# Performance work log

Measured on AMD Instinct MI355X. Metric: run time of the kernel, lower is better.

## Reference

```python
import math
import jax, jax.numpy as jnp
from jax import lax
import numpy as np

D_MODEL = 1024
BATCH = 4
SEQ = 8192
DEPTH = 2

CTX_LEN = 256
GRID_W = 64
N_EVEN = (DEPTH + 1) // 2
N_ODD = DEPTH // 2
NORM_EPS = 1e-6
ROPE_THETA = 10000.0
ROPE_DIM = 64
NEG_INF = -1e30

DA_HEADS = 4
DA_QK_DIM = 64
DA_V_DIM = 2 * DA_QK_DIM
DA_QK_W = DA_HEADS * 2 * DA_QK_DIM
WA_Q_HEADS = 8
WA_KV_HEADS = 2
WA_GROUP = WA_Q_HEADS // WA_KV_HEADS
WA_HEAD_DIM = 64
WINDOW = 128
BLOCK = 128

EVEN_WIDTHS = (DA_QK_W, DA_QK_W, DA_HEADS * DA_V_DIM, WA_Q_HEADS * WA_HEAD_DIM,
               WA_KV_HEADS * WA_HEAD_DIM, WA_KV_HEADS * WA_HEAD_DIM)
EVEN_IN = sum(EVEN_WIDTHS)
EVEN_SPLITS = tuple(int(v) for v in np.cumsum(EVEN_WIDTHS)[:-1])
EVEN_MIX = DA_HEADS * DA_V_DIM + WA_Q_HEADS * WA_HEAD_DIM

GLA_HEADS = 4
GLA_K_DIM = 64
GLA_V_DIM = 128
GLA_GATE_RANK = 16
GLA_GATE_NORM = 16.0
GLA_CHUNK = 64
LRU_WIDTH = 512
LRU_BLOCKS = 8
LRU_CONV = 4
CONV_LEFT = (LRU_CONV - 1) // 2
LRU_C = 8.0

ODD_WIDTHS = (GLA_HEADS * GLA_K_DIM, GLA_HEADS * GLA_K_DIM, GLA_HEADS * GLA_V_DIM,
              GLA_HEADS * GLA_V_DIM, 2 * GLA_GATE_RANK, LRU_WIDTH, LRU_WIDTH)
ODD_IN = sum(ODD_WIDTHS)
ODD_SPLITS = tuple(int(v) for v in np.cumsum(ODD_WIDTHS)[:-1])
ODD_MIX = GLA_HEADS * GLA_V_DIM + LRU_WIDTH

D_FF = ((8 * D_MODEL + 3 * 256 - 1) // (3 * 256)) * 256


def rms_norm(x, g):
    xf = x.astype(jnp.float32)
    y = xf * lax.rsqrt(jnp.mean(xf * xf, axis=-1, keepdims=True) + NORM_EPS)
    return (y * g.astype(jnp.float32)).astype(x.dtype)


def head_rms(x):
    xf = x.astype(jnp.float32)
    return xf * lax.rsqrt(jnp.mean(xf * xf, axis=-1, keepdims=True) + NORM_EPS)


def modulate(h, shift, scale):
    return h * (1 + scale) + shift


def swiglu(h, w_in, w_out):
    gate, up = jnp.split(h @ w_in, 2, axis=-1)
    return (jax.nn.silu(gate) * up) @ w_out


def rope_tables(n_tokens):
    n_rows = n_tokens // GRID_W
    row = jnp.broadcast_to(jnp.arange(n_rows)[:, None], (n_rows, GRID_W)).reshape(-1)
    col = jnp.broadcast_to(jnp.arange(GRID_W)[None, :], (n_rows, GRID_W)).reshape(-1)
    axis_dim = ROPE_DIM // 2
    inv_freq = ROPE_THETA ** (-jnp.arange(0, axis_dim, 2, dtype=jnp.float32) / axis_dim)
    ang_r = row.astype(jnp.float32)[:, None] * inv_freq
    ang_c = col.astype(jnp.float32)[:, None] * inv_freq
    return (jnp.cos(ang_r), jnp.sin(ang_r), jnp.cos(ang_c), jnp.sin(ang_c))


def _rot_half(x, cos, sin):
    x1, x2 = jnp.split(x, 2, axis=-1)
    return jnp.concatenate([x1 * cos - x2 * sin, x1 * sin + x2 * cos], axis=-1)


def apply_axial_rope(x, tables):
    shape = (1, x.shape[1]) + (1,) * (x.ndim - 3) + (-1,)
    cos_r, sin_r, cos_c, sin_c = (t.reshape(shape) for t in tables)
    xf = x.astype(jnp.float32)
    half = x.shape[-1] // 2
    out = jnp.concatenate([_rot_half(xf[..., :half], cos_r, sin_r),
                           _rot_half(xf[..., half:], cos_c, sin_c)], axis=-1)
    return out.astype(x.dtype)


def diff_attn_core(q, k, v, lam):
    s = jnp.einsum('bqhmd,bkhmd->bhmqk', q, k).astype(jnp.float32) * (DA_QK_DIM ** -0.5)
    p = jax.nn.softmax(s, axis=-1)
    w = p[:, :, 0] - lam * p[:, :, 1]
    return jnp.einsum('bhqk,bkhd->bqhd', w.astype(v.dtype), v)


def diff_head_out(o, lam_init):
    y = head_rms(o) * (1.0 - lam_init)
    return y.reshape(o.shape[0], o.shape[1], -1).astype(o.dtype)


def gqa_scores(q, k):
    return jnp.einsum('bqhgd,bkhd->bhgqk', q, k).astype(jnp.float32) * (WA_HEAD_DIM ** -0.5)


def gqa_values(p, v):
    return jnp.einsum('bhgqk,bkhd->bqhgd', p.astype(v.dtype), v)


def sink_softmax(scores, sink):
    s_sink = jnp.broadcast_to(sink[None, :, :, None, None], scores[0].shape[:-1] + (1,))
    p = jax.nn.softmax(jnp.concatenate([s_sink] + scores, axis=-1), axis=-1)
    bounds = [1]
    for s in scores:
        bounds.append(bounds[-1] + s.shape[-1])
    return [p[..., bounds[i]:bounds[i + 1]] for i in range(len(scores))]


def window_gqa(q, k, v, kc, vc, sink):
    B, L = q.shape[0], q.shape[1]
    nb = L // BLOCK

    def band(t):
        tp = jnp.pad(t, ((0, 0), (BLOCK, BLOCK)) + ((0, 0),) * (t.ndim - 2))
        tp = tp.reshape((B, nb + 2, BLOCK) + t.shape[2:])
        win = jnp.concatenate([tp[:, :-2], tp[:, 1:-1], tp[:, 2:]], axis=2)
        return win.swapaxes(0, 1)

    q_blocks = q.reshape((B, nb, BLOCK) + q.shape[2:]).swapaxes(0, 1)
    offs_q = jnp.arange(BLOCK)
    offs_k = jnp.arange(3 * BLOCK) - BLOCK
    rel_ok = jnp.abs(offs_k[None, :] - offs_q[:, None]) <= WINDOW

    def one_block(args):
        qq, kk, vv, bi = args
        kpos = bi * BLOCK + offs_k
        valid = rel_ok & ((kpos >= 0) & (kpos < L))[None, :]
        s_win = jnp.where(valid, gqa_scores(qq, kk), NEG_INF)
        p_ctx, p_win = sink_softmax([gqa_scores(qq, kc), s_win], sink)
        return gqa_values(p_ctx, vc) + gqa_values(p_win, vv)

    out = lax.map(one_block, (q_blocks, band(k), band(v), jnp.arange(nb)))
    return out.swapaxes(0, 1).reshape(B, L, -1)


def ctx_gqa(qc, kc, vc, sink):
    (p,) = sink_softmax([gqa_scores(qc, kc)], sink)
    o = gqa_values(p, vc)
    return o.reshape(o.shape[0], o.shape[1], -1)


def _split_even(p):
    B, T = p.shape[0], p.shape[1]
    qa, ka, va, qb, kb, vb = jnp.split(p, EVEN_SPLITS, axis=-1)
    return (qa.reshape(B, T, DA_HEADS, 2, DA_QK_DIM), ka.reshape(B, T, DA_HEADS, 2, DA_QK_DIM),
            va.reshape(B, T, DA_HEADS, DA_V_DIM),
            qb.reshape(B, T, WA_KV_HEADS, WA_GROUP, WA_HEAD_DIM),
            kb.reshape(B, T, WA_KV_HEADS, WA_HEAD_DIM), vb.reshape(B, T, WA_KV_HEADS, WA_HEAD_DIM))


def even_mixer(hc, hl, w_in, w_out, lam_vec, sink, lam_init, rope, need_ctx):
    B, L = hl.shape[0], hl.shape[1]
    qa_c, ka_c, va_c, qb_c, kb_c, vb_c = _split_even(hc @ w_in)
    qa_l, ka_l, va_l, qb_l, kb_l, vb_l = _split_even(hl @ w_in)
    qa_l, ka_l, qb_l, kb_l = (apply_axial_rope(t, rope) for t in (qa_l, ka_l, qb_l, kb_l))
    lv = lam_vec.astype(jnp.float32)
    lam = jnp.exp(jnp.sum(lv[0] * lv[1])) - jnp.exp(jnp.sum(lv[2] * lv[3])) + lam_init
    sink_g = sink.astype(jnp.float32).reshape(WA_KV_HEADS, WA_GROUP)

    k_all = jnp.concatenate([ka_c, ka_l], axis=1)
    v_all = jnp.concatenate([va_c, va_l], axis=1)
    nb = L // BLOCK
    qa_blocks = qa_l.reshape((B, nb, BLOCK) + qa_l.shape[2:]).swapaxes(0, 1)
    a_l = lax.map(lambda qq: diff_attn_core(qq, k_all, v_all, lam), qa_blocks)
    a_l = diff_head_out(a_l.swapaxes(0, 1).reshape(B, L, DA_HEADS, DA_V_DIM), lam_init)
    b_l = window_gqa(qb_l, kb_l, vb_l, kb_c, vb_c, sink_g)
    y_l = jnp.concatenate([a_l, b_l], axis=-1) @ w_out
    y_c = None
    if need_ctx:
        a_c = diff_head_out(diff_attn_core(qa_c, ka_c, va_c, lam), lam_init)
        b_c = ctx_gqa(qb_c, kb_c, vb_c, sink_g)
        y_c = jnp.concatenate([a_c, b_c], axis=-1) @ w_out
    return y_c, y_l


def gla_chunked(q, k, v, log_a, S0):
    B, T, H = q.shape[0], q.shape[1], q.shape[2]
    C = GLA_CHUNK
    n = T // C

    def to_chunks(t):
        return t.reshape(B, n, C, H, t.shape[-1]).transpose(1, 0, 3, 2, 4)

    causal = jnp.tril(jnp.ones((C, C), dtype=bool))[:, :, None]

    def step(S, inp):
        qc, kc, vc, gc = inp
        b = jnp.cumsum(gc, axis=2)
        b_last = b[:, :, -1]
        o_inter = jnp.einsum('bhcd,bhde->bhce', qc * jnp.exp(b), S)
        diff = jnp.where(causal, b[:, :, :, None, :] - b[:, :, None, :, :], -jnp.inf)
        A = jnp.einsum('bhid,bhjd,bhijd->bhij', qc, kc, jnp.exp(diff))
        o = o_inter + jnp.einsum('bhij,bhje->bhie', A, vc)
        S_new = jnp.exp(b_last)[..., None] * S + jnp.einsum(
            'bhcd,bhce->bhde', kc * jnp.exp(b_last[:, :, None] - b), vc)
        return S_new, o

    S, o = lax.scan(step, S0, (to_chunks(q), to_chunks(k), to_chunks(v), to_chunks(log_a)))
    o = o.transpose(1, 0, 3, 2, 4).reshape(B, T, H, v.shape[-1])
    return o, S


def centred_conv(x, w, b):
    T = x.shape[1]
    xp = jnp.pad(x, ((0, 0), (CONV_LEFT, LRU_CONV - 1 - CONV_LEFT), (0, 0)))
    return sum(xp[:, j:j + T] * w[j] for j in range(LRU_CONV)) + b


def rglru_coeffs(x, wa, ba, wx, bx, lam):
    f32 = jnp.float32
    xb = x.reshape(x.shape[:-1] + (LRU_BLOCKS, LRU_WIDTH // LRU_BLOCKS))
    r = jax.nn.sigmoid(jnp.einsum('btnc,ncd->btnd', xb, wa.astype(f32)).reshape(x.shape) + ba.astype(f32))
    i = jax.nn.sigmoid(jnp.einsum('btnc,ncd->btnd', xb, wx.astype(f32)).reshape(x.shape) + bx.astype(f32))
    log_a = -LRU_C * r * jax.nn.softplus(-lam.astype(f32))
    a = jnp.exp(log_a)
    u = jnp.sqrt(-jnp.expm1(2.0 * log_a)) * (i * x)
    return a, u


def linear_scan(a, u, h0):
    u = u.at[:, 0].add(a[:, 0] * h0)

    def combine(lhs, rhs):
        return lhs[0] * rhs[0], rhs[0] * lhs[1] + rhs[1]

    _, h = lax.associative_scan(combine, (a, u), axis=1)
    return h


def odd_mixer(hc, hl, w_in, w_out, gate_w, gate_b, gla_g, conv_w, conv_b,
              wa, ba, wx, bx, lam, need_ctx):
    f32 = jnp.float32
    B = hl.shape[0]

    def project(h):
# ... rest of the reference not shown
```

## Files before the change

### kernel.hip

```cpp
#include <hip/hip_runtime.h>
#include <hip/hip_cooperative_groups.h>
#include <cstdio>
namespace cg = cooperative_groups;

#define DI __device__ __forceinline__
#define LAS __attribute__((address_space(3)))
typedef unsigned short bf16_t;
typedef short bf16x8 __attribute__((ext_vector_type(8)));
typedef short s16x4 __attribute__((ext_vector_type(4)));
typedef float f32x2 __attribute__((ext_vector_type(2)));
typedef float f32x4 __attribute__((ext_vector_type(4)));
typedef float f32x16 __attribute__((ext_vector_type(16)));
typedef unsigned u32x2 __attribute__((ext_vector_type(2)));
typedef unsigned u32x4 __attribute__((ext_vector_type(4)));
typedef __bf16 bf16x2_t __attribute__((ext_vector_type(2)));

constexpr int NB = 4, LQ = 8192, LC = 256, DM = 1024;
constexpr int ML = NB * LQ, MC = NB * LC, MT = ML + MC;
constexpr int EIN = 2304, OINP = 2816, DFF = 2816;
constexpr int NCH = 132;
constexpr int NTHR = 512;
constexpr int LDS_BYTES = 147456;
constexpr float LOG2E = 1.4426950408889634f;

// ... 43 lines not shown
DI float neg_expm1(float x) { return x > -0.01f ? -x * (1.0f + x * (0.5f + x * 0.16666667f)) : 1.0f - __expf(x); }
#define MFMA32(a, b, c) __builtin_amdgcn_mfma_f32_32x32x16_bf16((a), (b), (c), 0, 0, 0)
DI f32x16 zero16() { f32x16 z; for (int i = 0; i < 16; ++i) z[i] = 0.f; return z; }
DI bf16x8 pack8(const f32x16& x, int s) {
    u32x4 p; p[0] = pk2(x[8 * s], x[8 * s + 1]); p[1] = pk2(x[8 * s + 2], x[8 * s + 3]); p[2] = pk2(x[8 * s + 4], x[8 * s + 5]); p[3] = pk2(x[8 * s + 6], x[8 * s + 7]);
    return __builtin_bit_cast(bf16x8, p);
}
DI bf16x8 tr_frag(LAS unsigned char* img, int pitch, int ka, int kb, int col0, int lane) {
    const int q_ = (lane & 15) >> 2, p_ = lane & 3;
    const s16x4 lo = __builtin_amdgcn_ds_read_tr16_b64_v4i16((LAS s16x4*)(img + (ka + q_) * pitch + (col0 + 4 * p_) * 2));
    const s16x4 hi = __builtin_amdgcn_ds_read_tr16_b64_v4i16((LAS s16x4*)(img + (kb + q_) * pitch + (col0 + 4 * p_) * 2));
    return __builtin_shufflevector(lo, hi, 0, 1, 2, 3, 4, 5, 6, 7);
}
DI int chunk_row0(int b, int cid) { return cid < 4 ? ML + b * LC + cid * 64 : b * LQ + (cid - 4) * 64; }

DI void tr_tile(LAS unsigned char* lds, const float* __restrict__ src, int ldsrc, int scol0, bool valid, int k0, bf16_t* __restrict__ dst, int lddst, int n0, int wv_) {
    LAS bf16_t* T = (LAS bf16_t*)lds;
    const int tid = otid(), nn = tid & 63, kq = tid >> 6;
#pragma unroll
    for (int it = 0; it < 8; ++it) { const int kk = kq + 8 * it; const float v = valid ? src[(size_t)(k0 + kk) * ldsrc + scol0 + nn] : 0.f; T[nn * 72 + kk] = f2bf(v); }
    __syncthreads();
    const int n = tid >> 3, ks = (tid & 7) * 8;
    const u32x4 w = *(LAS u32x4*)(T + n * 72 + ks);
    *(u32x4*)(dst + (size_t)(n0 + n) * lddst + k0 + ks) = w;
    __syncthreads();
}
DI void tr_tile4(LAS unsigned char* lds, const float* __restrict__ src, int ldsrc, int scol0, bool valid, int k0, bf16_t* __restrict__ dst, int lddst, int n0, int wv_) {
    LAS bf16_t* T = (LAS bf16_t*)lds;
    const int tid = otid(), nn = tid & 63, kq = tid >> 6;
    float v[32];
#pragma unroll
    for (int it = 0; it < 32; ++it) v[it] = valid ? src[(size_t)(k0 + kq + 8 * it) * ldsrc + scol0 + nn] : 0.f;
#pragma unroll
    for (int it = 0; it < 32; ++it) T[nn * 264 + kq + 8 * it] = f2bf(v[it]);
    __syncthreads();
// ... 45 lines not shown
        const double sr = r * (1.0 - r2 / 6.0 * (1.0 - r2 / 20.0 * (1.0 - r2 / 42.0 * (1.0 - r2 / 72.0 * (1.0 - r2 / 110.0 * (1.0 - r2 / 156.0))))));
        const double cr = 1.0 - r2 / 2.0 * (1.0 - r2 / 12.0 * (1.0 - r2 / 30.0 * (1.0 - r2 / 56.0 * (1.0 - r2 / 90.0 * (1.0 - r2 / 132.0)))));
        const int kq = ((int)kd) & 3;
        const double cs = kq == 0 ? cr : (kq == 1 ? -sr : (kq == 2 ? -cr : sr));
        const double sn = kq == 0 ? sr : (kq == 1 ? cr : (kq == 2 ? -sr : -cr));
        tab[idx * 2] = (float)cs; tab[idx * 2 + 1] = (float)sn;
    }
    { float* SM = (float*)(p.ws + WS_SMALL);
      for (int i = tid; i < 4096; i += NTHR) SM[SM_NORMG + i] = p.in[6][i];
      for (int i = tid; i < 8; i += NTHR) SM[SM_SINK + i] = p.in[10][i];
      for (int i = tid; i < 8192; i += NTHR) SM[SM_GGW + i] = p.in[13][i];
      for (int i = tid; i < 512; i += NTHR) SM[SM_GGB + i] = p.in[14][i];
      for (int i = tid; i < 128; i += NTHR) SM[SM_GNG + i] = p.in[15][i];
      for (int i = tid; i < 2048; i += NTHR) SM[SM_CW + i] = p.in[16][i];
      for (int i = tid; i < 512; i += NTHR) SM[SM_CB + i] = p.in[17][i];
      for (int i = tid; i < 1024; i += NTHR) SM[SM_BA + i] = p.in[19][i];
      for (int i = tid; i < 1024; i += NTHR) SM[SM_BX + i] = p.in[21][i];
      for (int i = tid; i < 1024; i += NTHR) SM[SM_LAM + i] = p.in[22][i];
      for (int i = tid; i < 1024; i += NTHR) SM[SM_FG + i] = p.in[25][i]; }
    if (tid == 0) { const float** tab = (const float**)(p.ws + WS_PTRS);
#pragma unroll
        for (int i = 0; i < 26; ++i) tab[i] = p.in[i]; }
    if (tid == 0) { const float* lv = p.in[9]; float s1 = 0.f, s2 = 0.f;
        for (int i = 0; i < 64; ++i) { s1 += lv[i] * lv[64 + i]; s2 += lv[128 + i] * lv[192 + i]; }
        ((float*)(p.ws + WS_SCAL))[0] = expf(s1) - expf(s2) + 0.2f; }
}
constexpr int PC0 = 144, PC1 = PC0 + 64, PC2 = PC1 + 176, PC3 = PC2 + 64, PC4 = PC3 + 352, PC5 = PC4 + 352, PC6 = PC5 + 176, PC7 = PC6 + 176, PC8 = PC7 + 32, PC9 = PC8 + 192, PC10 = PC9 + 1;
#define PREP_ONE_BODY(IN, WS) \
    if (it < PC0) tr_item(lds, it, IN(7), 1024, EIN, (bf16_t*)((WS) + WS_W_EIN), 0, wv_); \
    else if (it < PC1) tr_item(lds, it - PC0, IN(8), 1024, 1024, (bf16_t*)((WS) + WS_W_EOUT), 0, wv_); \
    else if (it < PC2) tr_item(lds, it - PC1, IN(11), 1024, 2592, (bf16_t*)((WS) + WS_W_OIN), 0, wv_); \
    else if (it < PC3) tr_item(lds, it - PC2, IN(12), 1024, 1024, (bf16_t*)((WS) + WS_W_OOUT), 0, wv_); \
    else if (it < PC4) tr_item(lds, it - PC3, IN(23), 1024, 5632, (bf16_t*)((WS) + WS_W_FIN), 1, wv_); \
    else if (it < PC5) tr_item(lds, it - PC4, IN(23) + (size_t)1024 * 5632, 1024, 5632, (bf16_t*)((WS) + WS_W_FIN) + (size_t)5632 * 1024, 1, wv_); \
    else if (it < PC6) tr_item(lds, it - PC5, IN(24), DFF, 1024, (bf16_t*)((WS) + WS_W_FOUT), 0, wv_); \
    else if (it < PC7) tr_item(lds, it - PC6, IN(24) + (size_t)DFF * 1024, DFF, 1024, (bf16_t*)((WS) + WS_W_FOUT) + (size_t)1024 * DFF, 0, wv_); \
    else if (it < PC8) { const int j = it - PC7; const int dir = j >> 4, gate = (j >> 3) & 1, n = j & 7; \
        const float* src = (gate ? IN(20) : IN(18)) + (size_t)(dir * 8 + n) * 4096; \
        tr_tile(lds, src, 64, 0, true, 0, (bf16_t*)((WS) + WS_WGT) + (size_t)((dir * 2 + gate) * 8 + n) * 4096, 64, 0, wv_); } \
    else if (it < PC9) { const int j = it - PC8; adaln_item(lds, IN(1), IN(3), IN(4), IN(5), (WS), j / 96, j % 96, wv_); }
DI void prep_one(LAS unsigned char* lds, const Params& p, int it, int wv_) {
#define PIN_(i) p.in[i]
    PREP_ONE_BODY(PIN_, p.ws)
    else tables_item(p, wv_);
#undef PIN_
}
DI void prep_one_tab(LAS unsigned char* lds, unsigned char* ws, int it, int wv_) {
    const float* const* tab = (const float* const*)(ws + WS_PTRS);
#define PIN_(i) tab[i]
    PREP_ONE_BODY(PIN_, ws)
#undef PIN_
}
DI void phase0(LAS unsigned char* lds, const Params& p, int G, int bid, int wv_) {
    for (int k = bid; k < 241; k += G) prep_one(lds, p, k < 144 ? k : (k < 240 ? PC8 + (k - 144) : PC9), wv_);
// ... 74 lines not shown
            if (has1) { *(u32x4*)(H + (size_t)r1 * DM + col) = w1[0]; *(u32x4*)(H + (size_t)r1 * DM + col + 8) = w1[1]; }
        } else {
#pragma unroll
            for (int q = 0; q < 4; ++q) { const f32x4 gg = *(const f32x4*)(g + col + 4 * q);
                const f32x4 x0 = {v0[4 * q], v0[4 * q + 1], v0[4 * q + 2], v0[4 * q + 3]}, x1 = {v1[4 * q], v1[4 * q + 1], v1[4 * q + 2], v1[4 * q + 3]};
                *(f32x4*)(out + (size_t)r0 * DM + col + 4 * q) = x0 * rstd0 * gg; if (has1) *(f32x4*)(out + (size_t)r1 * DM + col + 4 * q) = x1 * rstd1 * gg; }
        }
    }
}

namespace pg8 {
constexpr int BM = 256, BK = 64, HALF = 128, HTB = HALF * BK * 2, STAGE_BYTES = 8 * HTB, NXCD = 8, WGM = 8;
DI int lds_byte(int r, int c) { const int st = (r >> 4) * 2 + (c >> 5), rr = r & 15, cc = c & 31, ob = rr * 64 + cc * 2; return st * 1024 + (ob ^ (((ob >> 9) & 1) << 5)); }
DI void stage_rc(int b, int& R, int& C) { const int st = b / 1024, sb = b % 1024, swz = sb ^ (((sb >> 9) & 1) << 5); R = (st >> 1) * 16 + swz / 64; C = (st & 1) * 32 + (swz % 64) / 2; }
DI int perm32(int rho) { const int n = rho >> 4, i = rho & 15; return 8 * (i >> 2) + 4 * n + (i & 3); }
struct Unit { int pm, pn, half; };
struct Gemm { const bf16_t* A; const bf16_t* Bt; int M, N, K; };
struct StaticOrder {
    int nM, nN, nwg, G, c, nhalf;
    DI void init(int M, int N, int G_, int c_) { nM = M / BM; nN = N / BM; nwg = nM * nN; G = G_; c = c_; nhalf = 0; }
    DI bool next(int i, Unit& u) const {
        const long L = (long)i * G + c; u.half = -1;
        if (L >= nwg) { const int k = (int)(L - nwg); if (k >= nhalf) return false; u.half = k & 1; u.pm = 128 + (k >> 1) / nN; u.pn = (k >> 1) % nN; return true; }
        int wgid = (int)L; { const int q = nwg / NXCD, r = nwg % NXCD, xcd = wgid % NXCD, off = wgid / NXCD; wgid = (xcd < r ? xcd * (q + 1) : r * (q + 1) + (xcd - r) * q) + off; }
        const int nig = WGM * nN, gid = wgid / nig, fm = gid * WGM, gsz = (nM - fm) < WGM ? (nM - fm) : WGM;
        u.pm = fm + ((wgid % nig) % gsz); u.pn = (wgid % nig) / gsz; return true;
    }
};
enum { EPI_EVEN_IN = 0, EPI_RESID = 1, EPI_SWIGLU = 2, EPI_ODD_IN = 3 };
struct Epi { int mode; unsigned char* ws; const float* gate; };

DI void epilogue(const f32x4 (&acc)[2][2][4][2], const Unit& u, int wr, int wc, int fr_in, int fq_in, const Epi& E) {
    int fr = fr_in, fq = fq_in; asm volatile("" : "+v"(fr), "+v"(fq));
    bf16_t* const E_O = (bf16_t*)(E.ws + WS_P); bf16_t* const E_xb = (bf16_t*)(E.ws + WS_X); const float* const E_rope = (const float*)(E.ws + WS_ROPE);
    if (E.mode == EPI_RESID) {
        bf16_t* X = E_xb + ((size_t)u.pm * 256 + (u.half == 1 ? HALF : 0)) * DM;
        const int s = u.pm < 128 ? (u.pm >> 5) : 4; const int nai = u.half >= 0 ? 1 : 2;
#pragma unroll
        for (int bj = 0; bj < 2; ++bj) { const int col0 = u.pn * BM + bj * HALF + wc * 32 + 8 * fq;
            const f32x4 gv0 = *(const f32x4*)(E.gate + (size_t)s * 6144 + col0), gv1 = *(const f32x4*)(E.gate + (size_t)s * 6144 + col0 + 4);
            u32x4 xin[2][4];
#pragma unroll
            for (int ai = 0; ai < 2; ++ai)
#pragma unroll
                for (int m = 0; m < 4; ++m) if (ai < nai) xin[ai][m] = *(const u32x4*)(X + (size_t)(ai * HALF + wr * 64 + m * 16 + fr) * DM + col0);
#pragma unroll
            for (int ai = 0; ai < 2; ++ai)
#pragma unroll
                for (int m = 0; m < 4; ++m) { const u32x4 xi = xin[ai][m]; const f32x4 a0 = acc[ai][bj][m][0], a1 = acc[ai][bj][m][1]; u32x4 w;
                    w[0] = pk2(bflo(xi[0]) + gv0[0] * a0[0], bfhi(xi[0]) + gv0[1] * a0[1]); w[1] = pk2(bflo(xi[1]) + gv0[2] * a0[2], bfhi(xi[1]) + gv0[3] * a0[3]);
                    w[2] = pk2(bflo(xi[2]) + gv1[0] * a1[0], bfhi(xi[2]) + gv1[1] * a1[1]); w[3] = pk2(bflo(xi[3]) + gv1[2] * a1[2], bfhi(xi[3]) + gv1[3] * a1[3]);
                    if (ai < nai) *(u32x4*)(X + (size_t)(ai * HALF + wr * 64 + m * 16 + fr) * DM + col0) = w; }
            asm volatile("" ::: "memory"); }
    } else if (E.mode == EPI_SWIGLU) {
        const int f0 = u.pn * 128 + wc * 32 + 8 * fq;
#pragma unroll
        for (int ai = 0; ai < 2; ++ai)
#pragma unroll
            for (int m = 0; m < 4; ++m) { const size_t row = (size_t)u.pm * BM + ai * HALF + wr * 64 + m * 16 + fr;
                const f32x4 g0 = acc[ai][0][m][0], g1 = acc[ai][0][m][1], u0 = acc[ai][1][m][0], u1 = acc[ai][1][m][1];
                u32x4 w; w[0] = pk2(siluf_(g0[0]) * u0[0], siluf_(g0[1]) * u0[1]); w[1] = pk2(siluf_(g0[2]) * u0[2], siluf_(g0[3]) * u0[3]);
                w[2] = pk2(siluf_(g1[0]) * u1[0], siluf_(g1[1]) * u1[1]); w[3] = pk2(siluf_(g1[2]) * u1[2], siluf_(g1[3]) * u1[3]);
                *(u32x4*)(E_O + row * DFF + f0) = w; }
    } else if (E.mode == EPI_ODD_IN) {
#pragma unroll
        for (int bj = 0; bj < 2; ++bj) { const int col0 = u.pn * BM + bj * HALF + wc * 32 + 8 * fq; const float sc = col0 < 256 ? 0.125f : 1.0f;
#pragma unroll
            for (int ai = 0; ai < 2; ++ai)
#pragma unroll
                for (int m = 0; m < 4; ++m) { const size_t row = (size_t)u.pm * BM + ai * HALF + wr * 64 + m * 16 + fr;
                    const f32x4 v0 = acc[ai][bj][m][0] * sc, v1 = acc[ai][bj][m][1] * sc;
                    u32x4 w; w[0] = pk2(v0[0], v0[1]); w[1] = pk2(v0[2], v0[3]); w[2] = pk2(v1[0], v1[1]); w[3] = pk2(v1[2], v1[3]);
                    if (col0 < 2592) *(u32x4*)(E_O + row * OINP + col0) = w; } }
    } else {
        const bool latent = u.pm < 128;
#pragma unroll
        for (int bj = 0; bj < 2; ++bj) { const int cb = u.pn * BM + bj * HALF + wc * 32;
            const bool roped = latent && (cb < 1024 || (cb >= 1536 && cb < 2176));
            const float qs = (cb < 512 || (cb >= 1536 && cb < 2048)) ? 0.125f * LOG2E : 1.0f;
            const int half = (cb >> 5) & 1;
#pragma unroll
            for (int ai = 0; ai < 2; ++ai)
#pragma unroll
                for (int m = 0; m < 4; ++m) { const int rl = ai * HALF + wr * 64 + m * 16 + fr; const size_t row = (size_t)u.pm * BM + rl;
                    f32x4 x1 = acc[ai][bj][m][0], x2 = acc[ai][bj][m][1];
                    if (roped) { const int t = ((u.pm & 31) << 8) + rl; const int pos = half ? (t & 63) : (t >> 6);
                        const f32x4 t0 = *(const f32x4*)(E_rope + (pos * 16 + 4 * fq) * 2), t1 = *(const f32x4*)(E_rope + (pos * 16 + 4 * fq) * 2 + 4);
                        const f32x4 cs = {t0[0], t0[2], t1[0], t1[2]}, sn = {t0[1], t0[3], t1[1], t1[3]};
                        const f32x4 o1 = x1 * cs - x2 * sn, o2 = x1 * sn + x2 * cs; x1 = o1; x2 = o2; }
                    x1 *= qs; x2 *= qs;
                    u32x2 w1, w2; w1[0] = pk2(x1[0], x1[1]); w1[1] = pk2(x1[2], x1[3]); w2[0] = pk2(x2[0], x2[1]); w2[1] = pk2(x2[2], x2[3]);
                    *(u32x2*)(E_O + row * EIN + cb + 4 * fq) = w1; *(u32x2*)(E_O + row * EIN + cb + 16 + 4 * fq) = w2; } }
    }
}

DI void gemm_phase(LAS unsigned char* lds, const Gemm g, const StaticOrder& S, const Epi& E, int wv_) {
    const int tid = otid(), wid = __builtin_amdgcn_readfirstlane(tid >> 6), lane = tid & 63, wr = wid >> 2, wc = wid & 3, fr = lane & 15, fq = lane >> 4;
    const int K = g.K, nt = K / BK;
    const bool perm = (E.mode != EPI_EVEN_IN);
    unsigned voffA[2], voffB[2];
#pragma unroll
    for (int i = 0; i < 2; ++i) { int R, C; stage_rc(tid * 16 + i * 8192, R, C); const int Rb = perm ? ((R & ~31) + perm32(R & 31)) : R;
        voffA[i] = (unsigned)(R * K + C) * 2u; voffB[i] = (unsigned)(Rb * K + C) * 2u; }
    const size_t kstep = (size_t)(BK * 2);
    const size_t hstep = (size_t)HALF * K * 2;
    const size_t tstep = 2 * hstep;
    const unsigned ldsw = (unsigned)wid * 1024u;
// ... 10 lines not shown
#define PG8_WAIT_L(n) asm volatile("s_waitcnt lgkmcnt(" #n ")" ::: "memory")
#define PG8_BAR __builtin_amdgcn_s_barrier()
#define PG8_SCHED __builtin_amdgcn_sched_barrier(0)
    Unit cur, nxt; int ui = 0;
    if (!S.next(0, cur)) return;
    f32x4 acc[2][2][4][2];
#pragma unroll
    for (int a = 0; a < 2; ++a)
#pragma unroll
        for (int b = 0; b < 2; ++b)
#pragma unroll
            for (int m = 0; m < 4; ++m)
#pragma unroll
                for (int n = 0; n < 2; ++n) acc[a][b][m][n] = (f32x4){0.f, 0.f, 0.f, 0.f};
    bf16x8 At[4][2], B0[2][2], B1[2][2];
    const char* cA = (const char*)g.A + (size_t)cur.pm * tstep + (cur.half == 1 ? hstep : 0); const char* cB = (const char*)g.Bt + (size_t)cur.pn * tstep;
    PG8_STAGE(PG8_SB(0, 0), cB, voffB); PG8_STAGE(PG8_SA(0, 0), cA, voffA); PG8_STAGE(PG8_SB(0, 1), cB + hstep, voffB); PG8_STAGE(PG8_SA(0, 1), cA + hstep, voffA);
    if (wr == 1) PG8_BAR;
    PG8_WAIT_V(4); PG8_BAR;
    PG8_STAGE(PG8_SB(1, 0), cB + kstep, voffB); PG8_STAGE(PG8_SA(1, 0), cA + kstep, voffA); PG8_STAGE(PG8_SB(1, 1), cB + hstep + kstep, voffB);
    PG8_WAIT_V(6); PG8_BAR;
    for (;;) {
        const bool has_next = S.next(ui + 1, nxt);
        const char* nA = has_next ? (const char*)g.A + (size_t)nxt.pm * tstep + (nxt.half == 1 ? hstep : 0) : cA; const char* nB = has_next ? (const char*)g.Bt + (size_t)nxt.pn * tstep : cB;
        const bool hm = cur.half >= 0;
        for (int t = 0; t < nt; t += 2) {
            const bool last = (t == nt - 2);
            const char* a1 = cA + (size_t)(t + 1) * kstep;
            const char* a2 = last ? nA : cA + (size_t)(t + 2) * kstep; const char* b2 = last ? nB : cB + (size_t)(t + 2) * kstep;
            const char* a3 = a2 + kstep; const char* b3 = b2 + kstep;
            PG8_LDB(B0, 0, 0); PG8_SCHED; PG8_LDA(At, 0, 0); PG8_STAGE(PG8_SA(1, 1), a1 + hstep, voffA);
            PG8_WAIT_L(8); PG8_BAR; PG8_WAIT_L(0); PG8_MMA(0, 0, At, B0); PG8_BAR; PG8_SCHED;
            PG8_LDB(B1, 0, 1); PG8_STAGE(PG8_SB(0, 0), b2, voffB);
            PG8_BAR; PG8_WAIT_L(0); PG8_MMA(0, 1, At, B1); PG8_BAR;
            if (!hm) PG8_LDA(At, 0, 1); PG8_STAGE(PG8_SA(0, 0), a2, voffA);
            PG8_BAR; PG8_WAIT_L(0); if (!hm) PG8_MMA(1, 0, At, B0); PG8_BAR; PG8_SCHED;
            PG8_STAGE(PG8_SB(0, 1), b2 + hstep, voffB);
            PG8_WAIT_V(6); PG8_BAR; if (!hm) PG8_MMA(1, 1, At, B1); PG8_BAR;
            PG8_LDB(B0, 1, 0); PG8_SCHED; PG8_LDA(At, 1, 0); PG8_STAGE(PG8_SA(0, 1), a2 + hstep, voffA);
            PG8_WAIT_L(8); PG8_BAR; PG8_WAIT_L(0); PG8_MMA(0, 0, At, B0); PG8_BAR; PG8_SCHED;
            PG8_LDB(B1, 1, 1); PG8_STAGE(PG8_SB(1, 0), b3, voffB);
            PG8_BAR; PG8_WAIT_L(0); PG8_MMA(0, 1, At, B1); PG8_BAR;
            if (!hm) PG8_LDA(At, 1, 1); PG8_STAGE(PG8_SA(1, 0), a3, voffA);
            PG8_BAR; PG8_WAIT_L(0); if (!hm) PG8_MMA(1, 0, At, B0); PG8_BAR; PG8_SCHED;
            PG8_STAGE(PG8_SB(1, 1), b3 + hstep, voffB);
            PG8_WAIT_V(6); PG8_BAR; if (!hm) PG8_MMA(1, 1, At, B1); PG8_BAR;
        }
        epilogue(acc, cur, wr, wc, fr, fq, E);
        if (!has_next) break;
#pragma unroll
        for (int a = 0; a < 2; ++a)
#pragma unroll
            for (int b = 0; b < 2; ++b)
#pragma unroll
                for (int m = 0; m < 4; ++m)
#pragma unroll
                    for (int n = 0; n < 2; ++n) acc[a][b][m][n] = (f32x4){0.f, 0.f, 0.f, 0.f};
        cur = nxt; cA = nA; cB = nB; ++ui;
    }
    PG8_WAIT_V(0);
    if (wr == 0) PG8_BAR;
// ... 347 lines not shown
#pragma unroll
      for (int tap = 0; tap < 4; ++tap) { const int t = ts + i + tap - 1, tc = t < 0 ? 0 : (t >= seglen ? seglen - 1 : t);
          const bf16_t* zp = P1 + (size_t)(seg_row0 + tc) * OINP + 2080 + ch0; zz[tap][0] = *(const u32x4*)zp; zz[tap][1] = *(const u32x4*)(zp + 8); }
#pragma unroll
      for (int tap = 0; tap < 4; ++tap) { const int t = ts + i + tap - 1; const float ok = (t >= 0 && t < seglen) ? 1.f : 0.f; const float* wt = SM + SM_CW + tap * 512 + ch0; const u32x4 z0 = zz[tap][0], z1 = zz[tap][1];
#pragma unroll
          for (int j = 0; j < 4; ++j) { acc[2 * j] += bflo(z0[j]) * (wt[2 * j] * ok); acc[2 * j + 1] += bfhi(z0[j]) * (wt[2 * j + 1] * ok); acc[8 + 2 * j] += bflo(z1[j]) * (wt[8 + 2 * j] * ok); acc[8 + 2 * j + 1] += bfhi(z1[j]) * (wt[8 + 2 * j + 1] * ok); } }
      const int rowi = (c0 >> 6) * 64 + i, cc = c0 & 63; u32x4 x0, x1;
#pragma unroll
      for (int j = 0; j < 16; ++j) XR[rowi * 65 + cc + j] = acc[j];
#pragma unroll
      for (int j = 0; j < 4; ++j) { x0[j] = pk2(acc[2 * j], acc[2 * j + 1]); x1[j] = pk2(acc[8 + 2 * j], acc[8 + 2 * j + 1]); }
      *(LAS u32x4*)(XB + rowi * 72 + cc) = x0; *(LAS u32x4*)(XB + rowi * 72 + cc + 8) = x1; }
    __syncthreads();
    float av[32], uv[32];
    { const float sp = log1p_small(__expf(-lamv));
#pragma unroll
      for (int mt = 0; mt < 2; ++mt) { f32x16 ca = zero16(), cx = zero16();
#pragma unroll
          for (int ks = 0; ks < 4; ++ks) { const bf16x8 af = *(const LAS bf16x8*)(XB + (nbl * 64 + 32 * mt + l31) * 72 + 16 * ks + 8 * h); ca = MFMA32(af, wa[ks], ca); cx = MFMA32(af, wx[ks], cx); }
#pragma unroll
          for (int r = 0; r < 16; ++r) { const int i = 32 * mt + crow(r, h);
              const float rr = sigmoidf_(ca[r] + ba), ii = sigmoidf_(cx[r] + bx), la = -8.0f * rr * sp;
              const float aa = __expf(la); av[mt * 16 + r] = aa; uv[mt * 16 + r] = __builtin_amdgcn_sqrtf((1.0f - aa) * (1.0f + aa)) * (ii * XR[(nbl * 64 + i) * 65 + d]); } } }
    float ptot, hend;
    if (dir == 0) lru_scan_regs<0, FINAL>(av, uv, h_in, h, lane, ptot, hend); else lru_scan_regs<1, FINAL>(av, uv, h_in, h, lane, ptot, hend);
    if (!FINAL) { if (h == 0) { float* o = (float*)(p.ws + WS_LRUP) + cidx * 2; o[0] = ptot; o[1] = hend; } }
    else {
#pragma unroll
        for (int mt = 0; mt < 2; ++mt)
#pragma unroll
            for (int r = 0; r < 16; ++r) HS[((dir * 2 + nbl) * 64 + 32 * mt + crow(r, h)) * 65 + d] = uv[mt * 16 + r];
        __syncthreads();
        const int i = tid >> 3, c0 = (tid & 7) * 16, ch0 = nbp * 128 + c0, nl = c0 >> 6, cc = c0 & 63;
        const u32x4 z0 = zg0, z1 = zg1;
        u32x4 o0, o1;
#pragma unroll
        for (int j = 0; j < 4; ++j) { const LAS float* f0 = HS + ((0 * 2 + nl) * 64 + i) * 65 + cc; const LAS float* f1 = HS + ((1 * 2 + nl) * 64 + i) * 65 + cc;
            o0[j] = pk2((f0[2 * j] + f1[2 * j]) * gelu_tanh(bflo(z0[j])), (f0[2 * j + 1] + f1[2 * j + 1]) * gelu_tanh(bfhi(z0[j])));
// ... 89 lines not shown
        Params q = p; q.ws = p.ws + oz; q.out = p.out + oz;
        const Params& p = q;
        LAS unsigned char* lds = (LAS unsigned char*)lds_raw + oz;
        const int G = (int)gridDim.x + oz, bid = (int)blockIdx.x + oz;
        unsigned char* ws = p.ws;
        bf16_t* H = (bf16_t*)(ws + WS_H); bf16_t* PB = (bf16_t*)(ws + WS_P); bf16_t* MIX = (bf16_t*)(ws + WS_MIX);
        bf16_t* XB = (bf16_t*)(ws + WS_X);
        const float* MOD = (const float*)(ws + WS_MOD); const float* ROPE = (const float*)(ws + WS_ROPE);
        const int li = ph < 7 ? 0 : 1;
        const float* mod = MOD + (size_t)li * 5 * 6144; const float* SMALLP = (const float*)(ws + WS_SMALL);
        if (ph == 0) norm_phase(G, bid, MT, p.in[0], p.in[2], XB, SMALLP + SM_NORMG, mod, 0, 1024, H, wv_);
        else if (ph == 4) norm_phase_x<0>(G, bid, MT, XB, SMALLP + SM_NORMG + 1024, mod, 3072, 4096, H, nullptr, wv_);
        else if (ph == 7) norm_phase_x<0>(G, bid, MT, XB, SMALLP + SM_NORMG + 2048, mod, 0, 1024, H, nullptr, wv_);
        else if (ph == 13) norm_phase_x<0>(G, bid, ML, XB, SMALLP + SM_NORMG + 3072, mod, 3072, 4096, H, nullptr, wv_);
        else if (ph == 1 || ph == 3 || ph == 5 || ph == 6 || ph == 8 || ph == 12 || ph == 14 || ph == 15) {
            pg8::Gemm g; pg8::Epi E; E.ws = ws; E.gate = mod;
            if (ph == 1) { g = pg8::Gemm{H, (const bf16_t*)(ws + WS_W_EIN), MT, EIN, DM}; E.mode = pg8::EPI_EVEN_IN; }
            else if (ph == 3) { g = pg8::Gemm{MIX, (const bf16_t*)(ws + WS_W_EOUT), MT, DM, DM}; E.mode = pg8::EPI_RESID; E.gate = mod + 2048; }
            else if (ph == 5) { g = pg8::Gemm{H, (const bf16_t*)(ws + WS_W_FIN), MT, 5632, DM}; E.mode = pg8::EPI_SWIGLU; }
            else if (ph == 6) { g = pg8::Gemm{PB, (const bf16_t*)(ws + WS_W_FOUT), MT, DM, DFF}; E.mode = pg8::EPI_RESID; E.gate = mod + 5120; }
            else if (ph == 8) { g = pg8::Gemm{H, (const bf16_t*)(ws + WS_W_OIN), MT, OINP, DM}; E.mode = pg8::EPI_ODD_IN; }
            else if (ph == 12) { g = pg8::Gemm{MIX, (const bf16_t*)(ws + WS_W_OOUT), ML, DM, DM}; E.mode = pg8::EPI_RESID; E.gate = mod + 2048; }
            else if (ph == 14) { g = pg8::Gemm{H, (const bf16_t*)(ws + WS_W_FIN) + (size_t)5632 * 1024, ML, 5632, DM}; E.mode = pg8::EPI_SWIGLU; }
            else { g = pg8::Gemm{PB, (const bf16_t*)(ws + WS_W_FOUT) + (size_t)1024 * DFF, ML, DM, DFF}; E.mode = pg8::EPI_RESID; E.gate = mod + 5120; }
            pg8::StaticOrder S; S.init(g.M, g.N, G, bid);
            if (ph == 3 || ph == 6) { S.init(ML, g.N, G, bid); S.nhalf = 32; }
            pg8::gemm_phase(lds, g, S, E, wv_);
            if (ph == 1 || ph == 3 || ph == 6) {
                const int ntile = (g.M / 256) * (g.N / 256), full = ph == 1 ? ntile % G : 32;
                if (full != 0 && bid >= full && G > full) prep_slack(lds, ws, ph, bid - full, G - full, wv_); }
        }
        else if (ph == 2) attn_phase(lds, p, G, bid, wv_);
        else if (ph == 9) { for (int it = bid; it < 528 + 2112; it += G) { if (it < 528) gla_pass1(lds, p, it, wv_); else { lru_pass<false>(lds, p, it - 528, wv_);
#ifdef PROBE_LRU2
 lru_pass<false>(lds, p, it - 528, wv_);
#endif
 } } }
        else if (ph == 10) { for (int it = bid; it < 264; it += G) { if (it < 256) gla_scan(p, it, wv_); else lru_scan(p, it - 256, wv_); } }
        else if (ph == 11) { for (int it = bid; it < 512 + 2048; it += G) { if (it < 512) gla_pass3(lds, p, it, wv_);
                else { const int j = it - 512, nbp = j & 3, bc = j >> 2, lc = bc & 127, b = bc >> 7; lru_pass<true>(lds, p, ((b * NCH) + lc + 4) * 4 + nbp, wv_);
#ifdef PROBE_LRU2
 lru_pass<true>(lds, p, ((b * NCH) + lc + 4) * 4 + nbp, wv_);
#endif
 } } }
        else if (ph == 16) norm_phase_x<1>(G, bid, ML, XB, SMALLP + SM_FG, nullptr, 0, 0, nullptr, p.out, wv_);
// ... 27 lines not shown
```

Before: 3.459 ms.

## Drop half-tile GEMM scheduling, hoist RoPE loads, fold log2e into LRU gate weights

Removes the half-M-tile tail scheduling for the residual GEMMs in phases 3 and 6, so context tiles run as ordinary full tiles and slack work uses the plain tile-count remainder. Folds a -log2(e) factor into the RG-LRU gate weights and biases at prep time, so the LRU pass computes its sigmoids and decay with exp2 and reciprocal intrinsics instead of expf-based sigmoid. Hoists the RoPE table loads in the even-input epilogue out of the column loop and passes output pointers directly in the epilogue struct. The tradeoff is a different tail balance across workgroups and slightly different rounding in the LRU gates.

```diff
diff --git a/kernel.hip b/kernel.hip
--- a/kernel.hip
+++ b/kernel.hip
@@ -81,11 +81,11 @@
 }
 DI int chunk_row0(int b, int cid) { return cid < 4 ? ML + b * LC + cid * 64 : b * LQ + (cid - 4) * 64; }
 
-DI void tr_tile(LAS unsigned char* lds, const float* __restrict__ src, int ldsrc, int scol0, bool valid, int k0, bf16_t* __restrict__ dst, int lddst, int n0, int wv_) {
+DI void tr_tile(LAS unsigned char* lds, const float* __restrict__ src, int ldsrc, int scol0, bool valid, int k0, bf16_t* __restrict__ dst, int lddst, int n0, float scale, int wv_) {
     LAS bf16_t* T = (LAS bf16_t*)lds;
     const int tid = otid(), nn = tid & 63, kq = tid >> 6;
 #pragma unroll
-    for (int it = 0; it < 8; ++it) { const int kk = kq + 8 * it; const float v = valid ? src[(size_t)(k0 + kk) * ldsrc + scol0 + nn] : 0.f; T[nn * 72 + kk] = f2bf(v); }
+    for (int it = 0; it < 8; ++it) { const int kk = kq + 8 * it; const float v = valid ? src[(size_t)(k0 + kk) * ldsrc + scol0 + nn] * scale : 0.f; T[nn * 72 + kk] = f2bf(v); }
     __syncthreads();
     const int n = tid >> 3, ks = (tid & 7) * 8;
     const u32x4 w = *(LAS u32x4*)(T + n * 72 + ks);
@@ -161,8 +161,8 @@
       for (int i = tid; i < 128; i += NTHR) SM[SM_GNG + i] = p.in[15][i];
       for (int i = tid; i < 2048; i += NTHR) SM[SM_CW + i] = p.in[16][i];
       for (int i = tid; i < 512; i += NTHR) SM[SM_CB + i] = p.in[17][i];
-      for (int i = tid; i < 1024; i += NTHR) SM[SM_BA + i] = p.in[19][i];
-      for (int i = tid; i < 1024; i += NTHR) SM[SM_BX + i] = p.in[21][i];
+      for (int i = tid; i < 1024; i += NTHR) SM[SM_BA + i] = p.in[19][i] * -LOG2E;
+      for (int i = tid; i < 1024; i += NTHR) SM[SM_BX + i] = p.in[21][i] * -LOG2E;
       for (int i = tid; i < 1024; i += NTHR) SM[SM_LAM + i] = p.in[22][i];
       for (int i = tid; i < 1024; i += NTHR) SM[SM_FG + i] = p.in[25][i]; }
     if (tid == 0) { const float** tab = (const float**)(p.ws + WS_PTRS);
@@ -184,7 +184,7 @@
     else if (it < PC7) tr_item(lds, it - PC6, IN(24) + (size_t)DFF * 1024, DFF, 1024, (bf16_t*)((WS) + WS_W_FOUT) + (size_t)1024 * DFF, 0, wv_); \
     else if (it < PC8) { const int j = it - PC7; const int dir = j >> 4, gate = (j >> 3) & 1, n = j & 7; \
         const float* src = (gate ? IN(20) : IN(18)) + (size_t)(dir * 8 + n) * 4096; \
-        tr_tile(lds, src, 64, 0, true, 0, (bf16_t*)((WS) + WS_WGT) + (size_t)((dir * 2 + gate) * 8 + n) * 4096, 64, 0, wv_); } \
+        tr_tile(lds, src, 64, 0, true, 0, (bf16_t*)((WS) + WS_WGT) + (size_t)((dir * 2 + gate) * 8 + n) * 4096, 64, 0, -LOG2E, wv_); } \
     else if (it < PC9) { const int j = it - PC8; adaln_item(lds, IN(1), IN(3), IN(4), IN(5), (WS), j / 96, j % 96, wv_); }
 DI void prep_one(LAS unsigned char* lds, const Params& p, int it, int wv_) {
 #define PIN_(i) p.in[i]
@@ -289,28 +289,25 @@
 DI int lds_byte(int r, int c) { const int st = (r >> 4) * 2 + (c >> 5), rr = r & 15, cc = c & 31, ob = rr * 64 + cc * 2; return st * 1024 + (ob ^ (((ob >> 9) & 1) << 5)); }
 DI void stage_rc(int b, int& R, int& C) { const int st = b / 1024, sb = b % 1024, swz = sb ^ (((sb >> 9) & 1) << 5); R = (st >> 1) * 16 + swz / 64; C = (st & 1) * 32 + (swz % 64) / 2; }
 DI int perm32(int rho) { const int n = rho >> 4, i = rho & 15; return 8 * (i >> 2) + 4 * n + (i & 3); }
-struct Unit { int pm, pn, half; };
+struct Unit { int pm, pn; };
 struct Gemm { const bf16_t* A; const bf16_t* Bt; int M, N, K; };
 struct StaticOrder {
-    int nM, nN, nwg, G, c, nhalf;
-    DI void init(int M, int N, int G_, int c_) { nM = M / BM; nN = N / BM; nwg = nM * nN; G = G_; c = c_; nhalf = 0; }
+    int nM, nN, nwg, G, c;
+    DI void init(int M, int N, int G_, int c_) { nM = M / BM; nN = N / BM; nwg = nM * nN; G = G_; c = c_; }
     DI bool next(int i, Unit& u) const {
-        const long L = (long)i * G + c; u.half = -1;
-        if (L >= nwg) { const int k = (int)(L - nwg); if (k >= nhalf) return false; u.half = k & 1; u.pm = 128 + (k >> 1) / nN; u.pn = (k >> 1) % nN; return true; }
+        const long L = (long)i * G + c; if (L >= nwg) return false;
         int wgid = (int)L; { const int q = nwg / NXCD, r = nwg % NXCD, xcd = wgid % NXCD, off = wgid / NXCD; wgid = (xcd < r ? xcd * (q + 1) : r * (q + 1) + (xcd - r) * q) + off; }
         const int nig = WGM * nN, gid = wgid / nig, fm = gid * WGM, gsz = (nM - fm) < WGM ? (nM - fm) : WGM;
         u.pm = fm + ((wgid % nig) % gsz); u.pn = (wgid % nig) / gsz; return true;
     }
 };
 enum { EPI_EVEN_IN = 0, EPI_RESID = 1, EPI_SWIGLU = 2, EPI_ODD_IN = 3 };
-struct Epi { int mode; unsigned char* ws; const float* gate; };
-
-DI void epilogue(const f32x4 (&acc)[2][2][4][2], const Unit& u, int wr, int wc, int fr_in, int fq_in, const Epi& E) {
-    int fr = fr_in, fq = fq_in; asm volatile("" : "+v"(fr), "+v"(fq));
-    bf16_t* const E_O = (bf16_t*)(E.ws + WS_P); bf16_t* const E_xb = (bf16_t*)(E.ws + WS_X); const float* const E_rope = (const float*)(E.ws + WS_ROPE);
+struct Epi { int mode; bf16_t* O; bf16_t* xb; const float* gate; const float* rope; };
+
+DI void epilogue(const f32x4 (&acc)[2][2][4][2], const Unit& u, int wr, int wc, int fr, int fq, const Epi& E) {
     if (E.mode == EPI_RESID) {
-        bf16_t* X = E_xb + ((size_t)u.pm * 256 + (u.half == 1 ? HALF : 0)) * DM;
-        const int s = u.pm < 128 ? (u.pm >> 5) : 4; const int nai = u.half >= 0 ? 1 : 2;
+        bf16_t* X = E.xb + (size_t)u.pm * 256 * DM;
+        const int s = u.pm < 128 ? (u.pm >> 5) : 4;
 #pragma unroll
         for (int bj = 0; bj < 2; ++bj) { const int col0 = u.pn * BM + bj * HALF + wc * 32 + 8 * fq;
             const f32x4 gv0 = *(const f32x4*)(E.gate + (size_t)s * 6144 + col0), gv1 = *(const f32x4*)(E.gate + (size_t)s * 6144 + col0 + 4);
@@ -318,14 +315,14 @@
 #pragma unroll
             for (int ai = 0; ai < 2; ++ai)
 #pragma unroll
-                for (int m = 0; m < 4; ++m) if (ai < nai) xin[ai][m] = *(const u32x4*)(X + (size_t)(ai * HALF + wr * 64 + m * 16 + fr) * DM + col0);
+                for (int m = 0; m < 4; ++m) xin[ai][m] = *(const u32x4*)(X + (size_t)(ai * HALF + wr * 64 + m * 16 + fr) * DM + col0);
 #pragma unroll
             for (int ai = 0; ai < 2; ++ai)
 #pragma unroll
                 for (int m = 0; m < 4; ++m) { const u32x4 xi = xin[ai][m]; const f32x4 a0 = acc[ai][bj][m][0], a1 = acc[ai][bj][m][1]; u32x4 w;
                     w[0] = pk2(bflo(xi[0]) + gv0[0] * a0[0], bfhi(xi[0]) + gv0[1] * a0[1]); w[1] = pk2(bflo(xi[1]) + gv0[2] * a0[2], bfhi(xi[1]) + gv0[3] * a0[3]);
                     w[2] = pk2(bflo(xi[2]) + gv1[0] * a1[0], bfhi(xi[2]) + gv1[1] * a1[1]); w[3] = pk2(bflo(xi[3]) + gv1[2] * a1[2], bfhi(xi[3]) + gv1[3] * a1[3]);
-                    if (ai < nai) *(u32x4*)(X + (size_t)(ai * HALF + wr * 64 + m * 16 + fr) * DM + col0) = w; }
+                    *(u32x4*)(X + (size_t)(ai * HALF + wr * 64 + m * 16 + fr) * DM + col0) = w; }
             asm volatile("" ::: "memory"); }
     } else if (E.mode == EPI_SWIGLU) {
         const int f0 = u.pn * 128 + wc * 32 + 8 * fq;
@@ -336,7 +333,7 @@
                 const f32x4 g0 = acc[ai][0][m][0], g1 = acc[ai][0][m][1], u0 = acc[ai][1][m][0], u1 = acc[ai][1][m][1];
                 u32x4 w; w[0] = pk2(siluf_(g0[0]) * u0[0], siluf_(g0[1]) * u0[1]); w[1] = pk2(siluf_(g0[2]) * u0[2], siluf_(g0[3]) * u0[3]);
                 w[2] = pk2(siluf_(g1[0]) * u1[0], siluf_(g1[1]) * u1[1]); w[3] = pk2(siluf_(g1[2]) * u1[2], siluf_(g1[3]) * u1[3]);
-                *(u32x4*)(E_O + row * DFF + f0) = w; }
+                *(u32x4*)(E.O + row * DFF + f0) = w; }
     } else if (E.mode == EPI_ODD_IN) {
 #pragma unroll
         for (int bj = 0; bj < 2; ++bj) { const int col0 = u.pn * BM + bj * HALF + wc * 32 + 8 * fq; const float sc = col0 < 256 ? 0.125f : 1.0f;
@@ -346,26 +343,30 @@
                 for (int m = 0; m < 4; ++m) { const size_t row = (size_t)u.pm * BM + ai * HALF + wr * 64 + m * 16 + fr;
                     const f32x4 v0 = acc[ai][bj][m][0] * sc, v1 = acc[ai][bj][m][1] * sc;
                     u32x4 w; w[0] = pk2(v0[0], v0[1]); w[1] = pk2(v0[2], v0[3]); w[2] = pk2(v1[0], v1[1]); w[3] = pk2(v1[2], v1[3]);
-                    if (col0 < 2592) *(u32x4*)(E_O + row * OINP + col0) = w; } }
+                    if (col0 < 2592) *(u32x4*)(E.O + row * OINP + col0) = w; } }
     } else {
         const bool latent = u.pm < 128;
+        const int half = wc & 1;
+        f32x4 t0[2][4], t1[2][4];
+#pragma unroll
+        for (int ai = 0; ai < 2; ++ai)
+#pragma unroll
+            for (int m = 0; m < 4; ++m) { const int rl = ai * HALF + wr * 64 + m * 16 + fr; const int t = ((u.pm & 31) << 8) + rl; const int pos = half ? (t & 63) : (t >> 6);
+                t0[ai][m] = *(const f32x4*)(E.rope + (pos * 16 + 4 * fq) * 2); t1[ai][m] = *(const f32x4*)(E.rope + (pos * 16 + 4 * fq) * 2 + 4); }
 #pragma unroll
         for (int bj = 0; bj < 2; ++bj) { const int cb = u.pn * BM + bj * HALF + wc * 32;
             const bool roped = latent && (cb < 1024 || (cb >= 1536 && cb < 2176));
             const float qs = (cb < 512 || (cb >= 1536 && cb < 2048)) ? 0.125f * LOG2E : 1.0f;
-            const int half = (cb >> 5) & 1;
 #pragma unroll
             for (int ai = 0; ai < 2; ++ai)
 #pragma unroll
                 for (int m = 0; m < 4; ++m) { const int rl = ai * HALF + wr * 64 + m * 16 + fr; const size_t row = (size_t)u.pm * BM + rl;
                     f32x4 x1 = acc[ai][bj][m][0], x2 = acc[ai][bj][m][1];
-                    if (roped) { const int t = ((u.pm & 31) << 8) + rl; const int pos = half ? (t & 63) : (t >> 6);
-                        const f32x4 t0 = *(const f32x4*)(E_rope + (pos * 16 + 4 * fq) * 2), t1 = *(const f32x4*)(E_rope + (pos * 16 + 4 * fq) * 2 + 4);
-                        const f32x4 cs = {t0[0], t0[2], t1[0], t1[2]}, sn = {t0[1], t0[3], t1[1], t1[3]};
+                    if (roped) { const f32x4 a = t0[ai][m], c = t1[ai][m]; const f32x4 cs = {a[0], a[2], c[0], c[2]}, sn = {a[1], a[3], c[1], c[3]};
                         const f32x4 o1 = x1 * cs - x2 * sn, o2 = x1 * sn + x2 * cs; x1 = o1; x2 = o2; }
                     x1 *= qs; x2 *= qs;
                     u32x2 w1, w2; w1[0] = pk2(x1[0], x1[1]); w1[1] = pk2(x1[2], x1[3]); w2[0] = pk2(x2[0], x2[1]); w2[1] = pk2(x2[2], x2[3]);
-                    *(u32x2*)(E_O + row * EIN + cb + 4 * fq) = w1; *(u32x2*)(E_O + row * EIN + cb + 16 + 4 * fq) = w2; } }
+                    *(u32x2*)(E.O + row * EIN + cb + 4 * fq) = w1; *(u32x2*)(E.O + row * EIN + cb + 16 + 4 * fq) = w2; } }
     }
 }
 
@@ -406,7 +407,7 @@
 #pragma unroll
                 for (int n = 0; n < 2; ++n) acc[a][b][m][n] = (f32x4){0.f, 0.f, 0.f, 0.f};
     bf16x8 At[4][2], B0[2][2], B1[2][2];
-    const char* cA = (const char*)g.A + (size_t)cur.pm * tstep + (cur.half == 1 ? hstep : 0); const char* cB = (const char*)g.Bt + (size_t)cur.pn * tstep;
+    const char* cA = (const char*)g.A + (size_t)cur.pm * tstep; const char* cB = (const char*)g.Bt + (size_t)cur.pn * tstep;
     PG8_STAGE(PG8_SB(0, 0), cB, voffB); PG8_STAGE(PG8_SA(0, 0), cA, voffA); PG8_STAGE(PG8_SB(0, 1), cB + hstep, voffB); PG8_STAGE(PG8_SA(0, 1), cA + hstep, voffA);
     if (wr == 1) PG8_BAR;
     PG8_WAIT_V(4); PG8_BAR;
@@ -414,8 +415,7 @@
     PG8_WAIT_V(6); PG8_BAR;
     for (;;) {
         const bool has_next = S.next(ui + 1, nxt);
-        const char* nA = has_next ? (const char*)g.A + (size_t)nxt.pm * tstep + (nxt.half == 1 ? hstep : 0) : cA; const char* nB = has_next ? (const char*)g.Bt + (size_t)nxt.pn * tstep : cB;
-        const bool hm = cur.half >= 0;
+        const char* nA = has_next ? (const char*)g.A + (size_t)nxt.pm * tstep : cA; const char* nB = has_next ? (const char*)g.Bt + (size_t)nxt.pn * tstep : cB;
         for (int t = 0; t < nt; t += 2) {
             const bool last = (t == nt - 2);
             const char* a1 = cA + (size_t)(t + 1) * kstep;
@@ -425,18 +425,18 @@
             PG8_WAIT_L(8); PG8_BAR; PG8_WAIT_L(0); PG8_MMA(0, 0, At, B0); PG8_BAR; PG8_SCHED;
             PG8_LDB(B1, 0, 1); PG8_STAGE(PG8_SB(0, 0), b2, voffB);
             PG8_BAR; PG8_WAIT_L(0); PG8_MMA(0, 1, At, B1); PG8_BAR;
-            if (!hm) PG8_LDA(At, 0, 1); PG8_STAGE(PG8_SA(0, 0), a2, voffA);
-            PG8_BAR; PG8_WAIT_L(0); if (!hm) PG8_MMA(1, 0, At, B0); PG8_BAR; PG8_SCHED;
+            PG8_LDA(At, 0, 1); PG8_STAGE(PG8_SA(0, 0), a2, voffA);
+            PG8_BAR; PG8_WAIT_L(0); PG8_MMA(1, 0, At, B0); PG8_BAR; PG8_SCHED;
             PG8_STAGE(PG8_SB(0, 1), b2 + hstep, voffB);
-            PG8_WAIT_V(6); PG8_BAR; if (!hm) PG8_MMA(1, 1, At, B1); PG8_BAR;
+            PG8_WAIT_V(6); PG8_BAR; PG8_MMA(1, 1, At, B1); PG8_BAR;
             PG8_LDB(B0, 1, 0); PG8_SCHED; PG8_LDA(At, 1, 0); PG8_STAGE(PG8_SA(0, 1), a2 + hstep, voffA);
             PG8_WAIT_L(8); PG8_BAR; PG8_WAIT_L(0); PG8_MMA(0, 0, At, B0); PG8_BAR; PG8_SCHED;
             PG8_LDB(B1, 1, 1); PG8_STAGE(PG8_SB(1, 0), b3, voffB);
             PG8_BAR; PG8_WAIT_L(0); PG8_MMA(0, 1, At, B1); PG8_BAR;
-            if (!hm) PG8_LDA(At, 1, 1); PG8_STAGE(PG8_SA(1, 0), a3, voffA);
-            PG8_BAR; PG8_WAIT_L(0); if (!hm) PG8_MMA(1, 0, At, B0); PG8_BAR; PG8_SCHED;
+            PG8_LDA(At, 1, 1); PG8_STAGE(PG8_SA(1, 0), a3, voffA);
+            PG8_BAR; PG8_WAIT_L(0); PG8_MMA(1, 0, At, B0); PG8_BAR; PG8_SCHED;
             PG8_STAGE(PG8_SB(1, 1), b3 + hstep, voffB);
-            PG8_WAIT_V(6); PG8_BAR; if (!hm) PG8_MMA(1, 1, At, B1); PG8_BAR;
+            PG8_WAIT_V(6); PG8_BAR; PG8_MMA(1, 1, At, B1); PG8_BAR;
         }
         epilogue(acc, cur, wr, wc, fr, fq, E);
         if (!has_next) break;
@@ -814,15 +814,15 @@
       *(LAS u32x4*)(XB + rowi * 72 + cc) = x0; *(LAS u32x4*)(XB + rowi * 72 + cc + 8) = x1; }
     __syncthreads();
     float av[32], uv[32];
-    { const float sp = log1p_small(__expf(-lamv));
+    { const float sp = log1p_small(__expf(-lamv)), cexp = -8.0f * LOG2E * sp;
 #pragma unroll
       for (int mt = 0; mt < 2; ++mt) { f32x16 ca = zero16(), cx = zero16();
 #pragma unroll
           for (int ks = 0; ks < 4; ++ks) { const bf16x8 af = *(const LAS bf16x8*)(XB + (nbl * 64 + 32 * mt + l31) * 72 + 16 * ks + 8 * h); ca = MFMA32(af, wa[ks], ca); cx = MFMA32(af, wx[ks], cx); }
 #pragma unroll
           for (int r = 0; r < 16; ++r) { const int i = 32 * mt + crow(r, h);
-              const float rr = sigmoidf_(ca[r] + ba), ii = sigmoidf_(cx[r] + bx), la = -8.0f * rr * sp;
-              const float aa = __expf(la); av[mt * 16 + r] = aa; uv[mt * 16 + r] = __builtin_amdgcn_sqrtf((1.0f - aa) * (1.0f + aa)) * (ii * XR[(nbl * 64 + i) * 65 + d]); } } }
+              const float rr = __builtin_amdgcn_rcpf(1.0f + __builtin_amdgcn_exp2f(ca[r] + ba)), ii = __builtin_amdgcn_rcpf(1.0f + __builtin_amdgcn_exp2f(cx[r] + bx));
+              const float aa = __builtin_amdgcn_exp2f(cexp * rr); av[mt * 16 + r] = aa; uv[mt * 16 + r] = __builtin_amdgcn_sqrtf(__builtin_fmaf(-aa, aa, 1.0f)) * (ii * XR[(nbl * 64 + i) * 65 + d]); } } }
     float ptot, hend;
     if (dir == 0) lru_scan_regs<0, FINAL>(av, uv, h_in, h, lane, ptot, hend); else lru_scan_regs<1, FINAL>(av, uv, h_in, h, lane, ptot, hend);
     if (!FINAL) { if (h == 0) { float* o = (float*)(p.ws + WS_LRUP) + cidx * 2; o[0] = ptot; o[1] = hend; } }
@@ -942,7 +942,7 @@
         else if (ph == 7) norm_phase_x<0>(G, bid, MT, XB, SMALLP + SM_NORMG + 2048, mod, 0, 1024, H, nullptr, wv_);
         else if (ph == 13) norm_phase_x<0>(G, bid, ML, XB, SMALLP + SM_NORMG + 3072, mod, 3072, 4096, H, nullptr, wv_);
         else if (ph == 1 || ph == 3 || ph == 5 || ph == 6 || ph == 8 || ph == 12 || ph == 14 || ph == 15) {
-            pg8::Gemm g; pg8::Epi E; E.ws = ws; E.gate = mod;
+            pg8::Gemm g; pg8::Epi E; E.xb = XB; E.rope = ROPE; E.gate = mod; E.O = PB;
             if (ph == 1) { g = pg8::Gemm{H, (const bf16_t*)(ws + WS_W_EIN), MT, EIN, DM}; E.mode = pg8::EPI_EVEN_IN; }
             else if (ph == 3) { g = pg8::Gemm{MIX, (const bf16_t*)(ws + WS_W_EOUT), MT, DM, DM}; E.mode = pg8::EPI_RESID; E.gate = mod + 2048; }
             else if (ph == 5) { g = pg8::Gemm{H, (const bf16_t*)(ws + WS_W_FIN), MT, 5632, DM}; E.mode = pg8::EPI_SWIGLU; }
@@ -952,11 +952,10 @@
             else if (ph == 14) { g = pg8::Gemm{H, (const bf16_t*)(ws + WS_W_FIN) + (size_t)5632 * 1024, ML, 5632, DM}; E.mode = pg8::EPI_SWIGLU; }
             else { g = pg8::Gemm{PB, (const bf16_t*)(ws + WS_W_FOUT) + (size_t)1024 * DFF, ML, DM, DFF}; E.mode = pg8::EPI_RESID; E.gate = mod + 5120; }
             pg8::StaticOrder S; S.init(g.M, g.N, G, bid);
-            if (ph == 3 || ph == 6) { S.init(ML, g.N, G, bid); S.nhalf = 32; }
             pg8::gemm_phase(lds, g, S, E, wv_);
             if (ph == 1 || ph == 3 || ph == 6) {
-                const int ntile = (g.M / 256) * (g.N / 256), full = ph == 1 ? ntile % G : 32;
-                if (full != 0 && bid >= full && G > full) prep_slack(lds, ws, ph, bid - full, G - full, wv_); }
+                const int ntile = (g.M / 256) * (g.N / 256), full = ntile % G;
+                if (full != 0 && bid >= full) prep_slack(lds, ws, ph, bid - full, G - full, wv_); }
         }
         else if (ph == 2) attn_phase(lds, p, G, bid, wv_);
         else if (ph == 9) { for (int it = bid; it < 528 + 2112; it += G) { if (it < 528) gla_pass1(lds, p, it, wv_); else { lru_pass<false>(lds, p, it - 528, wv_);
```

Result: faster. 3.345 ms (-3.3%).
